# Optimization experiments

Hardware: AMD Instinct MI355X
Metric: run time of the kernel (lower is better)

The kernel has to match this reference:

```python
import jax, jax.numpy as jnp
from jax import lax

D_MODEL = 1024
BATCH = 8
SEQ = 4096
DEPTH = 2
DEC_BATCH = 16
DEC_SEQ = 32
PAST_LEN = 4096

CHUNK = 64
N_MEM = 256
MEM_HEADS = 4
MEM_HEAD_DIM = D_MODEL // MEM_HEADS
D_FF = 2816
LRU_WIDTH = D_MODEL // 2
LRU_BLOCKS = 8
LRU_BLOCK = LRU_WIDTH // LRU_BLOCKS
CONV_WIDTH = 4
LRU_C = 8.0
RET_HEADS = 4
RET_WIDTH = D_MODEL // 2
RET_HEAD_DIM = RET_WIDTH // RET_HEADS
ROPE_BASE = 10000.0
L0_IN = 2 * LRU_WIDTH + 4 * RET_WIDTH
RWKV_HEAD = 64
RWKV_HEADS = D_MODEL // RWKV_HEAD
LORA_W = 64
LORA_A = 64
LORA_G = 128
LN_EPS = 1e-5
RWKV_GN_EPS = 64e-5
ALPHA = (2 * DEPTH) ** 0.25
BETA = (8 * DEPTH) ** -0.25


def layer_norm(x, g, b, eps=LN_EPS):
    xf = x.astype(jnp.float32)
    mu = xf.mean(-1, keepdims=True)
    var = jnp.square(xf - mu).mean(-1, keepdims=True)
    return ((xf - mu) * lax.rsqrt(var + eps) * g + b).astype(x.dtype)


def post_norm(x, sub, g, b):
    return layer_norm(ALPHA * x + sub, g, b)


def swiglu(x, w_up, w_down):
    gate, up = jnp.split(x @ w_up, 2, axis=-1)
    return (jax.nn.silu(gate) * up) @ w_down


def causal_conv(x, buf, w, b):
    T = x.shape[1]
    xpad = jnp.concatenate([buf.astype(x.dtype), x], axis=1)
    y = b + sum(xpad[:, j:j + T] * w[j] for j in range(CONV_WIDTH))
    return y, xpad[:, T:]


def rg_lru(x, h0, w_a, b_a, w_x, b_x, lam):
    B, T, _ = x.shape
    xb = x.reshape(B, T, LRU_BLOCKS, LRU_BLOCK)
    r = jax.nn.sigmoid(jnp.einsum('btgi,gij->btgj', xb, w_a).reshape(B, T, LRU_WIDTH) + b_a)
    i = jax.nn.sigmoid(jnp.einsum('btgi,gij->btgj', xb, w_x).reshape(B, T, LRU_WIDTH) + b_x)
    log_a = -LRU_C * jax.nn.softplus(-lam.astype(jnp.float32)) * r.astype(jnp.float32)
    a = jnp.exp(log_a)
    u = jnp.sqrt(-jnp.expm1(2.0 * log_a)) * (i * x).astype(jnp.float32)
    u = u.at[:, 0].add(a[:, 0] * h0.astype(jnp.float32))

    def combine(c1, c2):
        a1, b1 = c1
        a2, b2 = c2
        return a1 * a2, a2 * b1 + b2

    _, h = lax.associative_scan(combine, (a, u), axis=1)
    return h.astype(x.dtype), h[:, -1].astype(h0.dtype)


def rotary(x, pos):
    half = x.shape[-1] // 2
    inv_freq = ROPE_BASE ** (-jnp.arange(half, dtype=jnp.float32) / half)
    ang = pos.astype(jnp.float32)[:, None] * inv_freq[None, :]
    cos = jnp.cos(ang)[None, :, None, :]
    sin = jnp.sin(ang)[None, :, None, :]
    xf = x.astype(jnp.float32)
    x1, x2 = xf[..., :half], xf[..., half:]
    return jnp.concatenate([x1 * cos - x2 * sin, x1 * sin + x2 * cos], axis=-1)


def retention(q, k, v, s0, chunk):
    B, T, H, dk = q.shape
    dv = v.shape[-1]
    n = T // chunk
    log_g = jnp.log1p(-(2.0 ** (-5.0 - jnp.arange(H, dtype=jnp.float32))))
    qc = q.astype(jnp.float32).reshape(B, n, chunk, H, dk)
    kc = (k.astype(jnp.float32) * dk ** -0.5).reshape(B, n, chunk, H, dk)
    vc = v.astype(jnp.float32).reshape(B, n, chunk, H, dv)
    idx = jnp.arange(chunk, dtype=jnp.float32)
    diff = idx[:, None] - idx[None, :]
    dmask = jnp.where(diff >= 0, jnp.exp(log_g[:, None, None] * jnp.maximum(diff, 0.0)), 0.0)
    scores = jnp.einsum('bnihd,bnjhd->bnhij', qc, kc) * dmask
    inner = jnp.einsum('bnhij,bnjhv->bnihv', scores, vc)
    zeta = jnp.exp(log_g[:, None] * (chunk - 1.0 - idx)[None, :])
    kv_chunk = jnp.einsum('bnjhd,hj,bnjhv->bnhdv', kc, zeta, vc)
    chunk_decay = jnp.exp(log_g * chunk)[None, :, None, None]

    def step(S, kv):
        return chunk_decay * S + kv, S

    s_last, s_prev = lax.scan(step, s0.astype(jnp.float32), jnp.moveaxis(kv_chunk, 1, 0))
    s_prev = jnp.moveaxis(s_prev, 0, 1)
    xi = jnp.exp(log_g[None, :] * (idx[:, None] + 1.0))[:, :, None]
    cross = jnp.einsum('bnihd,bnhdv->bnihv', qc, s_prev) * xi
    return (inner + cross).reshape(B, T, H, dv), s_last


def mixer_ab(x, pos, conv_buf, h0, s0, w_in, conv_w, conv_b, lru_wa, lru_ba, lru_wx, lru_bx,
             lru_lambda, ret_gn_g, ret_gn_b, w_out):
    B, T, _ = x.shape
    xa, ga, q, k, v, g = jnp.split(x @ w_in, 6, axis=-1)
    xc, new_buf = causal_conv(xa, conv_buf, conv_w, conv_b)
    h, h_last = rg_lru(xc, h0, lru_wa, lru_ba, lru_wx, lru_bx, lru_lambda)
    ya = h * jax.nn.gelu(ga)
    q = rotary(q.reshape(B, T, RET_HEADS, RET_HEAD_DIM), pos)
    k = rotary(k.reshape(B, T, RET_HEADS, RET_HEAD_DIM), pos)
    v = v.reshape(B, T, RET_HEADS, RET_HEAD_DIM)
    o, s_last = retention(q, k, v, s0, min(CHUNK, T))
    o = layer_norm(o, ret_gn_g.reshape(RET_HEADS, RET_HEAD_DIM), ret_gn_b.reshape(RET_HEADS, RET_HEAD_DIM))
    yb = o.reshape(B, T, RET_WIDTH).astype(x.dtype) * jax.nn.silu(g)
    y = jnp.concatenate([ya, yb], axis=-1) @ w_out
    return y, (new_buf, h_last, s_last.astype(s0.dtype))


def mixer_c(x, shift_buf, s0, mu, w_rkv, w0, w1, w2, a0, a1, a2, g1, g2, k_k, k_a, r_k,
            gn_g, gn_b, w_out):
    B, T, D = x.shape
    f32 = jnp.float32
    x_prev = jnp.concatenate([shift_buf.astype(x.dtype), x[:, :-1]], axis=1)
    xm = x[None] + (x_prev - x)[None] * mu[:, None, None, :]
    rkv = jnp.einsum('pbtd,pde->pbte', xm[:3], w_rkv)
    r, k, v = rkv[0], rkv[1], rkv[2]
    w = -jax.nn.softplus(-(w0 + jnp.tanh(xm[3] @ w1) @ w2)) - 0.5
    decay = jnp.exp(-jnp.exp(w.astype(f32)))
    iclr = jax.nn.sigmoid(a0 + (xm[4] @ a1) @ a2)
    g = jax.nn.sigmoid(xm[5] @ g1) @ g2
    hs = lambda t: t.reshape(B, T, RWKV_HEADS, RWKV_HEAD).astype(f32)
    r, k, v, decay, iclr = hs(r), hs(k), hs(v), hs(decay), hs(iclr)
    kk = k * k_k.reshape(RWKV_HEADS, RWKV_HEAD)
    kk = kk / jnp.maximum(jnp.linalg.norm(kk, axis=-1, keepdims=True), 1e-12)
    k = k * (1.0 + (iclr - 1.0) * k_a.reshape(RWKV_HEADS, RWKV_HEAD))

    def step(S, inp):
        r_t, w_t, k_t, v_t, kk_t, b_t = inp
        sa = jnp.einsum('bhvk,bhk->bhv', S, -kk_t)
        S = S * w_t[:, :, None, :] + sa[..., None] * b_t[:, :, None, :] + v_t[..., None] * k_t[:, :, None, :]
        return S, jnp.einsum('bhvk,bhk->bhv', S, r_t)

    tm = lambda t: jnp.moveaxis(t, 1, 0)
    s_last, o = lax.scan(step, s0.astype(f32), (tm(r), tm(decay), tm(k), tm(v), tm(kk), tm(kk * iclr)))
    o = jnp.moveaxis(o, 0, 1)
    o = layer_norm(o, gn_g.reshape(RWKV_HEADS, RWKV_HEAD), gn_b.reshape(RWKV_HEADS, RWKV_HEAD), RWKV_GN_EPS)
    o = o + (r * k * r_k).sum(-1, keepdims=True) * v
    y = (o.reshape(B, T, D).astype(x.dtype) * g) @ w_out
    return y, (x[:, -1:].astype(shift_buf.dtype), s_last.astype(s0.dtype))


def cross_attn(x, mem_k, mem_v, w_q, w_o):
    B, T, D = x.shape
    q = (x @ w_q).reshape(B, T, MEM_HEADS, MEM_HEAD_DIM)
    s = jnp.einsum('bthd,bmhd->bhtm', q, mem_k).astype(jnp.float32) * MEM_HEAD_DIM ** -0.5
    p = jax.nn.softmax(s, axis=-1).astype(x.dtype)
    o = jnp.einsum('bhtm,bmhd->bthd', p, mem_v).reshape(B, T, D)
    return o @ w_o


def run_trunk(x, pos, mem_k, mem_v, states, ln_g, ln_b, ffn_up, ffn_down, xa_q, xa_o, mixer_params):
    new_states = []
    for layer in range(DEPTH):
        x = post_norm(x, 0.5 * swiglu(x, ffn_up[layer, 0], ffn_down[layer, 0]), ln_g[layer, 0], ln_b[layer, 0])
        if layer % 2 == 0:
            y, st = mixer_ab(x, pos, *states[layer], *mixer_params[layer])
        else:
            y, st = mixer_c(x, *states[layer], *mixer_params[layer])
        x = post_norm(x, y, ln_g[layer, 1], ln_b[layer, 1])
        x = post_norm(x, cross_attn(x, mem_k[layer], mem_v[layer], xa_q[layer], xa_o[layer]),
                      ln_g[layer, 2], ln_b[layer, 2])
        x = post_norm(x, 0.5 * swiglu(x, ffn_up[layer, 1], ffn_down[layer, 1]), ln_g[layer, 3], ln_b[layer, 3])
        new_states.append(st)
    return x, new_states


def setup_inputs(seed: int = 0) -> dict:
    key = jax.random.key(seed)
    ks = iter(jax.random.split(key, 64))
    f32 = jnp.float32

    def nrm(shape, scale):
        return scale * jax.random.normal(next(ks), shape, f32)

    def uni(shape, lo, hi):
        return jax.random.uniform(next(ks), shape, f32, minval=lo, maxval=hi)

    D = D_MODEL
    lam_p = uni((LRU_WIDTH,), 0.9, 0.999)
    return {
        'x_prompt': nrm((BATCH, SEQ, D), 1.0),
        'x_sample': nrm((DEC_BATCH, DEC_SEQ, D), 1.0),
        'mem_prompt': nrm((BATCH, N_MEM, D), 1.0),
        'state_conv0': nrm((DEC_BATCH, CONV_WIDTH - 1, LRU_WIDTH), 1.0),
        'state_lru0': nrm((DEC_BATCH, LRU_WIDTH), 0.5),
        'state_ret0': nrm((DEC_BATCH, RET_HEADS, RET_HEAD_DIM, RET_HEAD_DIM), 0.5),
        'state_shift1': nrm((DEC_BATCH, 1, D), 1.0),
        'state_wkv1': nrm((DEC_BATCH, RWKV_HEADS, RWKV_HEAD, RWKV_HEAD), 0.5),
        'cache_mem_k': nrm((DEPTH, DEC_BATCH, N_MEM, MEM_HEADS, MEM_HEAD_DIM), 1.0),
        'cache_mem_v': nrm((DEPTH, DEC_BATCH, N_MEM, MEM_HEADS, MEM_HEAD_DIM), 1.0),
        'ln_g': 1.0 + nrm((DEPTH, 4, D), 0.02),
        'ln_b': nrm((DEPTH, 4, D), 0.02),
        'ffn_up': nrm((DEPTH, 2, D, 2 * D_FF), D ** -0.5),
        'ffn_down': nrm((DEPTH, 2, D_FF, D), BETA * D_FF ** -0.5),
        'xa_q': nrm((DEPTH, D, D), D ** -0.5),
        'xa_k': nrm((DEPTH, D, D), D ** -0.5),
        'xa_v': nrm((DEPTH, D, D), D ** -0.5),
        'xa_o': nrm((DEPTH, D, D), BETA * D ** -0.5),
        'l0_w_in': nrm((D, L0_IN), D ** -0.5),
        'l0_conv_w': nrm((CONV_WIDTH, LRU_WIDTH), CONV_WIDTH ** -0.5),
        'l0_conv_b': nrm((LRU_WIDTH,), 0.01),
        'l0_lru_wa': nrm((LRU_BLOCKS, LRU_BLOCK, LRU_BLOCK), LRU_BLOCK ** -0.5),
        'l0_lru_ba': nrm((LRU_WIDTH,), 0.01),
        'l0_lru_wx': nrm((LRU_BLOCKS, LRU_BLOCK, LRU_BLOCK), LRU_BLOCK ** -0.5),
# ... rest of the reference not shown
```

## Files before the change

### kernel.hip

```cpp
#include <hip/hip_runtime.h>
#include <hip/hip_cooperative_groups.h>
#include <cstdio>
#include <cstdint>
namespace cg = cooperative_groups;

#define LAS __attribute__((address_space(3)))
#define DEV __device__ __forceinline__
typedef unsigned short bf16_t;
typedef short bf16x8 __attribute__((ext_vector_type(8)));
typedef float f32x4 __attribute__((ext_vector_type(4)));
typedef unsigned u32x4 __attribute__((ext_vector_type(4)));
typedef unsigned u32x2 __attribute__((ext_vector_type(2)));

constexpr int MTOK = 33280, DM = 1024, MPROMPT = 32768, NTHR = 512;
constexpr int LDS_BYTES = 147456;
#define DBG_C 64
#define DBG_C_RET 64
#define DBG_SCANREP 1
#define DBG_MIXREP 1
#define DBG_GREP 1
#define DBG_SYNCREP 0
#define DBG_LNREP 1
#define DBG_ATTREP 1
#define DBG_PREPREP 1
#define DBG_YSCALE 1.0f
#define DBG_SHSCALE 1.0f
#define DBG_WKVSCALE 1.0f
#define DBG_RETSCALE 1.0f
#define DBG_LRUSCALE 1.0f
#define DBG_CONVSCALE 1.0f
constexpr size_t E_EL = (size_t)MTOK * DM;
constexpr size_t W_UP = 0;
constexpr size_t W_DN = W_UP + (size_t)4 * 5632 * 1024;
constexpr size_t W_XQ = W_DN + (size_t)4 * 1024 * 2816;
constexpr size_t W_XO = W_XQ + (size_t)2 * 1048576;
constexpr size_t W_KV = W_XO + (size_t)2 * 1048576;
constexpr size_t W_IN = W_KV + (size_t)4096 * 1024;
constexpr size_t W_O0 = W_IN + (size_t)3072 * 1024;
constexpr size_t W_P1 = W_O0 + (size_t)1048576;
constexpr size_t W_L2 = W_P1 + (size_t)3328 * 2048;
constexpr size_t W_O1 = W_L2 + (size_t)3072 * 256;
constexpr size_t W_END = W_O1 + (size_t)1048576;
constexpr size_t KV_EL = (size_t)2 * 24 * 256 * 1024;
constexpr size_t WS_KB = W_END * 2;
constexpr size_t WS_VT = WS_KB + KV_EL * 2;
constexpr size_t WS_XB = WS_VT + KV_EL * 2;
constexpr size_t WS_A1 = WS_XB + E_EL * 2;
constexpr size_t WS_A2 = WS_A1 + E_EL * 2;
constexpr size_t WS_A3 = WS_A2 + E_EL * 2;
constexpr size_t WS_A4 = WS_A3 + E_EL * 2;
constexpr size_t WS_HL = WS_A4 + E_EL * 2;
constexpr size_t WS_END = WS_HL + (size_t)MTOK * 256 * 2;
constexpr size_t O_Y = 0, O_MK = 34078720, O_MV = 38273024, O_PCONV = 42467328, O_PLRU = 42479616, O_PRET = 42483712,
                 O_PSHIFT = 43008000, O_PWKV = 43016192, O_SCONV = 43540480, O_SLRU = 43565056, O_SRET = 43573248,
                 O_SSHIFT = 44621824, O_SWKV = 44638208;

struct KP { const float* in[45]; float* out; unsigned char* ws; int ph_lo, ph_hi; };

DEV int ltid() { int t = threadIdx.x; asm volatile("" : "+v"(t)); return t; }
DEV const float* pin(const KP& P, int k) { asm volatile("" : "+s"(k)); return P.in[k]; }
#define PIN(k) pin(P, k)
typedef float f32x2_t __attribute__((ext_vector_type(2)));
typedef __bf16 bf16x2_t __attribute__((ext_vector_type(2)));
DEV unsigned pk2(float lo, float hi) { const f32x2_t v = {lo, hi}; return __builtin_bit_cast(unsigned, __builtin_convertvector(v, bf16x2_t)); }
DEV float bflo(unsigned u) { return __uint_as_float(u << 16); }
DEV float bfhi(unsigned u) { return __uint_as_float(u & 0xffff0000u); }
DEV float bf1(bf16_t b) { return __uint_as_float(((unsigned)b) << 16); }
DEV bf16_t f2bf(float f) { return (bf16_t)(pk2(f, f) & 0xffffu); }
DEV float sigmoidf_(float x) { return __builtin_amdgcn_rcpf(1.f + __expf(-x)); }
DEV float tanhf_(float x) { return 1.f - 2.f / (__expf(2.f * x) + 1.f); }
template <int CTRL> DEV float dppf(float v) { return __builtin_bit_cast(float, __builtin_amdgcn_update_dpp(0, __builtin_bit_cast(int, v), CTRL, 0xf, 0xf, true)); }
DEV float red8(float v) { v += dppf<0xB1>(v); v += dppf<0x4E>(v); v += dppf<0x141>(v); return v; }
DEV float red16(float v) { v = red8(v); v += dppf<0x140>(v); return v; }
DEV float wave_sum(float v) {
#pragma unroll
    for (int o = 1; o < 64; o <<= 1) v += __shfl_xor(v, o);
    return v;
}
DEV void unpack8(u32x4 u, float* f) { f[0] = bflo(u.x); f[1] = bfhi(u.x); f[2] = bflo(u.y); f[3] = bfhi(u.y); f[4] = bflo(u.z); f[5] = bfhi(u.z); f[6] = bflo(u.w); f[7] = bfhi(u.w); }
DEV u32x4 pack8(const float* f) { u32x4 o; o.x = pk2(f[0], f[1]); o.y = pk2(f[2], f[3]); o.z = pk2(f[4], f[5]); o.w = pk2(f[6], f[7]); return o; }
DEV f32x4 mfma16(bf16x8 a, bf16x8 b, f32x4 c) { return __builtin_amdgcn_mfma_f32_16x16x32_bf16(a, b, c, 0, 0, 0); }

namespace pg8 {
constexpr int BM = 256, BK = 64, HALF = 128, HTB = HALF * BK * 2, NXCD = 8, WGM = 8;
DEV int lds_byte(int r, int c) { const int st = (r >> 4) * 2 + (c >> 5), rr = r & 15, cc = c & 31, ob = rr * 64 + cc * 2; return st * 1024 + (ob ^ (((ob >> 9) & 1) << 5)); }
DEV void stage_rc(int b, int& R, int& C) { const int st = b / 1024, sb = b % 1024, swz = sb ^ (((sb >> 9) & 1) << 5); R = (st >> 1) * 16 + swz / 64; C = (st & 1) * 32 + (swz % 64) / 2; }
DEV int perm32(int rho) { const int n = rho >> 4, i = rho & 15; return 8 * (i >> 2) + 4 * n + (i & 3); }
struct Unit { int pm, pn; };
struct Gemm { const bf16_t* A0; const bf16_t* A1; const bf16_t* Bt; int lda, K, nt0, M, N; };
struct StaticOrder {
    int nM, nN, nwg, G, c;
    DEV void init(int M, int N, int G_, int c_) { nM = M / BM; nN = N / BM; nwg = nM * nN; G = G_; c = c_; }
    DEV bool next(int i, Unit& u) const {
        const long L = (long)i * G + c; if (L >= nwg) return false;
        int wgid = (int)L; { const int q = nwg / NXCD, r = nwg % NXCD, xcd = wgid % NXCD, off = wgid / NXCD; wgid = (xcd < r ? xcd * (q + 1) : r * (q + 1) + (xcd - r) * q) + off; }
        const int nig = WGM * nN, gid = wgid / nig, fm = gid * WGM, gsz = (nM - fm) < WGM ? (nM - fm) : WGM;
        u.pm = fm + ((wgid % nig) % gsz); u.pn = (wgid % nig) / gsz; return true;
    }
};

template <class Epi>
DEV void gemm_phase(LAS unsigned char* lds, const Gemm g, const StaticOrder& S, const Epi& E) {
    const int tid = ltid(), wid = __builtin_amdgcn_readfirstlane(tid >> 6), lane = tid & 63, wr = wid >> 2, wc = wid & 3, fr = lane & 15, fq = lane >> 4;
    const int K = g.K, nt = K / BK, lda = g.lda, nt0 = g.nt0;
    unsigned voffA[2], voffB[2];
#pragma unroll
    for (int i = 0; i < 2; ++i) { int R, C; stage_rc(tid * 16 + i * 8192, R, C); const int Rb = (R & ~31) + perm32(R & 31);
        voffA[i] = (unsigned)(R * lda + C) * 2u; voffB[i] = (unsigned)(Rb * K + C) * 2u; }
    const size_t kstep = (size_t)(BK * 2);
    const size_t hstepA = (size_t)HALF * lda * 2, hstepB = (size_t)HALF * K * 2;
    const size_t tstepA = 2 * hstepA, tstepB = 2 * hstepB;
    const unsigned ldsw = (unsigned)wid * 1024u;
    const int aoff = lds_byte(wr * 64 + fr, fq * 8), boff = lds_byte(wc * 32 + fr, fq * 8);
    const char* const gA0 = (const char*)g.A0; const char* const gA1 = (const char*)g.A1 - (size_t)nt0 * kstep;
#define PG8_AK(rowoff, kt) (((kt) < nt0 ? gA0 : gA1) + (rowoff) + (size_t)(kt) * kstep)
#define PG8_SA(b, h) (((b) * 2 + (h)) * HTB)
#define PG8_SB(b, h) ((4 + (b) * 2 + (h)) * HTB)
#define PG8_STAGE(bufoff, gbase, voff) do { _Pragma("unroll") for (int _i = 0; _i < 2; ++_i) \
        __builtin_amdgcn_global_load_lds((const unsigned*)((const char*)(gbase) + (voff)[_i]), (LAS unsigned*)(lds + (bufoff) + ldsw + _i * 8192), 16, 0, 0); } while (0)
#define PG8_LDA(dst, b, h) do { _Pragma("unroll") for (int m = 0; m < 4; ++m) _Pragma("unroll") for (int k = 0; k < 2; ++k) dst[m][k] = *(const LAS bf16x8*)(lds + PG8_SA(b, h) + aoff + m * 2048 + k * 1024); } while (0)
#define PG8_LDB(dst, b, h) do { _Pragma("unroll") for (int n = 0; n < 2; ++n) _Pragma("unroll") for (int k = 0; k < 2; ++k) dst[n][k] = *(const LAS bf16x8*)(lds + PG8_SB(b, h) + boff + n * 2048 + k * 1024); } while (0)
#define PG8_MMA(ai, bj, At, Bt) do { __builtin_amdgcn_s_setprio(1); _Pragma("unroll") for (int m = 0; m < 4; ++m) _Pragma("unroll") for (int n = 0; n < 2; ++n) _Pragma("unroll") for (int k = 0; k < 2; ++k) \
        acc[ai][bj][m][n] = __builtin_amdgcn_mfma_f32_16x16x32_bf16(Bt[n][k], At[m][k], acc[ai][bj][m][n], 0, 0, 0); __builtin_amdgcn_s_setprio(0); } while (0)
#define PG8_WAIT_V(n) asm volatile("s_waitcnt vmcnt(" #n ")" ::: "memory")
#define PG8_WAIT_L(n) asm volatile("s_waitcnt lgkmcnt(" #n ")" ::: "memory")
#define PG8_BAR __builtin_amdgcn_s_barrier()
#define PG8_SCHED __builtin_amdgcn_sched_barrier(0)
    Unit cur, nxt; int ui = 0;
    if (!S.next(0, cur)) return;
    f32x4 acc[2][2][4][2];
#pragma unroll
    for (int a = 0; a < 2; ++a)
#pragma unroll
        for (int b = 0; b < 2; ++b)
#pragma unroll
            for (int m = 0; m < 4; ++m)
#pragma unroll
                for (int n = 0; n < 2; ++n) acc[a][b][m][n] = (f32x4){0.f, 0.f, 0.f, 0.f};
    bf16x8 At[4][2], B0[2][2], B1[2][2];
    size_t cAo = (size_t)cur.pm * tstepA; const char* cB = (const char*)g.Bt + (size_t)cur.pn * tstepB;
    { const char* a0p = PG8_AK(cAo, 0); const char* a1p = PG8_AK(cAo, 1);
      PG8_STAGE(PG8_SB(0, 0), cB, voffB); PG8_STAGE(PG8_SA(0, 0), a0p, voffA); PG8_STAGE(PG8_SB(0, 1), cB + hstepB, voffB); PG8_STAGE(PG8_SA(0, 1), a0p + hstepA, voffA);
      if (wr == 1) PG8_BAR;
      PG8_WAIT_V(4); PG8_BAR;
      PG8_STAGE(PG8_SB(1, 0), cB + kstep, voffB); PG8_STAGE(PG8_SA(1, 0), a1p, voffA); PG8_STAGE(PG8_SB(1, 1), cB + hstepB + kstep, voffB);
      PG8_WAIT_V(6); PG8_BAR; }
    for (;;) {
        const bool has_next = S.next(ui + 1, nxt);
        const size_t nAo = has_next ? (size_t)nxt.pm * tstepA : cAo; const char* nB = has_next ? (const char*)g.Bt + (size_t)nxt.pn * tstepB : cB;
        for (int t = 0; t < nt; t += 2) {
            const bool last = (t == nt - 2);
            const char* a1 = PG8_AK(cAo, t + 1);
            const char* a2 = last ? PG8_AK(nAo, 0) : PG8_AK(cAo, t + 2); const char* b2 = last ? nB : cB + (size_t)(t + 2) * kstep;
            const char* a3 = last ? PG8_AK(nAo, 1) : PG8_AK(cAo, t + 3); const char* b3 = b2 + kstep;
            PG8_LDB(B0, 0, 0); PG8_SCHED; PG8_LDA(At, 0, 0); PG8_STAGE(PG8_SA(1, 1), a1 + hstepA, voffA);
            PG8_WAIT_L(8); PG8_BAR; PG8_WAIT_L(0); PG8_MMA(0, 0, At, B0); PG8_BAR; PG8_SCHED;
            PG8_LDB(B1, 0, 1); PG8_STAGE(PG8_SB(0, 0), b2, voffB);
            PG8_BAR; PG8_WAIT_L(0); PG8_MMA(0, 1, At, B1); PG8_BAR;
            PG8_LDA(At, 0, 1); PG8_STAGE(PG8_SA(0, 0), a2, voffA);
            PG8_BAR; PG8_WAIT_L(0); PG8_MMA(1, 0, At, B0); PG8_BAR; PG8_SCHED;
            PG8_STAGE(PG8_SB(0, 1), b2 + hstepB, voffB);
            PG8_WAIT_V(6); PG8_BAR; PG8_MMA(1, 1, At, B1); PG8_BAR;
            PG8_LDB(B0, 1, 0); PG8_SCHED; PG8_LDA(At, 1, 0); PG8_STAGE(PG8_SA(0, 1), a2 + hstepA, voffA);
            PG8_WAIT_L(8); PG8_BAR; PG8_WAIT_L(0); PG8_MMA(0, 0, At, B0); PG8_BAR; PG8_SCHED;
            PG8_LDB(B1, 1, 1); PG8_STAGE(PG8_SB(1, 0), b3, voffB);
            PG8_BAR; PG8_WAIT_L(0); PG8_MMA(0, 1, At, B1); PG8_BAR;
            PG8_LDA(At, 1, 1); PG8_STAGE(PG8_SA(1, 0), a3, voffA);
            PG8_BAR; PG8_WAIT_L(0); PG8_MMA(1, 0, At, B0); PG8_BAR; PG8_SCHED;
            PG8_STAGE(PG8_SB(1, 1), b3 + hstepB, voffB);
            PG8_WAIT_V(6); PG8_BAR; PG8_MMA(1, 1, At, B1); PG8_BAR;
        }
        E(acc, cur, wr, wc, fr, fq);
        if (!has_next) break;
#pragma unroll
        for (int a = 0; a < 2; ++a)
#pragma unroll
            for (int b = 0; b < 2; ++b)
#pragma unroll
                for (int m = 0; m < 4; ++m)
#pragma unroll
                    for (int n = 0; n < 2; ++n) acc[a][b][m][n] = (f32x4){0.f, 0.f, 0.f, 0.f};
        cur = nxt; cAo = nAo; cB = nB; ++ui;
    }
    PG8_WAIT_V(0);
    if (wr == 0) PG8_BAR;
    PG8_BAR;
#undef PG8_AK
#undef PG8_SA
#undef PG8_SB
#undef PG8_STAGE
#undef PG8_LDA
#undef PG8_LDB
#undef PG8_MMA
#undef PG8_WAIT_V
#undef PG8_WAIT_L
#undef PG8_BAR
#undef PG8_SCHED
}
}

struct EpiP { bf16_t* o0; bf16_t* o1; bf16_t* o2; bf16_t* o3; float* f0; const float* v0; const float* v1; int ldc; float s; };
typedef f32x4 AccT[2][2][4][2];
template <int MODE> struct Epi {
    EpiP p;
    DEV void operator()(const AccT& acc, const pg8::Unit& u, int wr, int wc, int fr, int fq) const {
        const int row0 = u.pm * 256 + wr * 64 + fr;
        const int cl = wc * 32 + 8 * fq;
#pragma unroll
        for (int ai = 0; ai < 2; ++ai)
#pragma unroll
            for (int m = 0; m < 4; ++m) {
                const size_t row = (size_t)(row0 + ai * 128 + m * 16);
                if (MODE == 1) {
                    float h[8];
#pragma unroll
                    for (int n = 0; n < 2; ++n)
#pragma unroll
                        for (int i = 0; i < 4; ++i) { const float gt = acc[ai][0][m][n][i], up = acc[ai][1][m][n][i]; h[n * 4 + i] = gt * sigmoidf_(gt) * up; }
                    *(u32x4*)(p.o0 + row * 2816 + u.pn * 128 + cl) = pack8(h);
                } else {
#pragma unroll
                    for (int bj = 0; bj < 2; ++bj) {
                        float v[8];
#pragma unroll
                        for (int n = 0; n < 2; ++n)
#pragma unroll
                            for (int i = 0; i < 4; ++i) v[n * 4 + i] = acc[ai][bj][m][n][i];
                        const int col = u.pn * 256 + bj * 128 + cl;
                        if (MODE == 0) {
                            *(u32x4*)(p.o0 + row * p.ldc + col) = pack8(v);
                        } else if (MODE == 2) {
                            bf16_t* xp = p.o0 + row * 1024 + col; float x[8]; unpack8(*(const u32x4*)xp, x);
#pragma unroll
                            for (int i = 0; i < 8; ++i) x[i] = 1.41421356237f * x[i] + p.s * v[i];
                            *(u32x4*)xp = pack8(x);
                        } else if (MODE == 3) {
                            if (u.pn < 12) { bf16_t* base = p.o0 + (size_t)(u.pn >> 2) * E_EL;
                                *(u32x4*)(base + row * 1024 + (col & 1023)) = pack8(v);
                            } else { const int c = bj * 128 + cl;
                                if (bj == 1) {
#pragma unroll
                                    for (int i = 0; i < 8; ++i) v[i] = sigmoidf_(v[i]);
                                } else if (wc < 2) {
#pragma unroll
                                    for (int i = 0; i < 8; ++i) v[i] = tanhf_(v[i]);
                                }
                                *(u32x4*)(p.o3 + row * 256 + c) = pack8(v); }
                        } else if (MODE == 4) {
                            const int c = col & 1023;
                            if (u.pn < 4) {
#pragma unroll
                                for (int i = 0; i < 8; ++i) v[i] = 0.60653066f * sigmoidf_(p.v0[c + i] + v[i]);
                                *(u32x4*)(p.o0 + row * 1024 + c) = pack8(v);
                            } else if (u.pn < 8) {
#pragma unroll
                                for (int i = 0; i < 8; ++i) v[i] = sigmoidf_(p.v1[c + i] + v[i]);
                                *(u32x4*)(p.o1 + row * 1024 + c) = pack8(v);
                            } else *(u32x4*)(p.o2 + row * 1024 + c) = pack8(v);
                        } else if (MODE == 5) {
                            const int which = col >> 10, c = col & 1023, l = which & 1;
                            float* fo = p.f0 + (which < 2 ? O_MK : O_MV) + (size_t)l * 2097152 + row * 1024 + c;
                            *(f32x4*)fo = (f32x4){v[0], v[1], v[2], v[3]}; *(f32x4*)(fo + 4) = (f32x4){v[4], v[5], v[6], v[7]};
                            const int b = (int)(row >> 8), mem = (int)(row & 255);
                            if (which < 2) { *(u32x4*)(p.o0 + ((size_t)(l * 24 + b) * 256 + mem) * 1024 + c) = pack8(v); }
                            else { const int hh = c >> 8, d = c & 255; bf16_t* vt = p.o1 + ((size_t)((l * 24 + b) * 4 + hh) * 256 + d) * 256 + mem;
#pragma unroll
                                for (int i = 0; i < 8; ++i) vt[(size_t)i * 256] = f2bf(v[i]); }
                        }
                    }
                }
            }
    }
};

struct GD { pg8::Gemm g; EpiP ep; int mode; int coff; };
DEV void run_gemm(const GD& d, unsigned char* smem) {
    pg8::StaticOrder S; const int G = gridDim.x; S.init(d.g.M, d.g.N, G, (int)((blockIdx.x + d.coff) % G));
    LAS unsigned char* lds = (LAS unsigned char*)smem;
    switch (d.mode) {
        case 0: { Epi<0> e{d.ep}; pg8::gemm_phase(lds, d.g, S, e); } break;
        case 1: { Epi<1> e{d.ep}; pg8::gemm_phase(lds, d.g, S, e); } break;
        case 2: { Epi<2> e{d.ep}; pg8::gemm_phase(lds, d.g, S, e); } break;
        case 3: { Epi<3> e{d.ep}; pg8::gemm_phase(lds, d.g, S, e); } break;
        case 4: { Epi<4> e{d.ep}; pg8::gemm_phase(lds, d.g, S, e); } break;
        default: { Epi<5> e{d.ep}; pg8::gemm_phase(lds, d.g, S, e); } break;
    }
}

struct TcTile { const float* src; bf16_t* dst; const float* mu; int ld, col0, k0, ldd, n0, kd0, smode; };
DEV void tconv_load(const TcTile& t, int tid, f32x4 (&v)[2]) {
#pragma unroll
    for (int i = 0; i < 2; ++i) {
        const int kk = (tid >> 4) + 32 * i, c4 = (tid & 15) * 4;
        v[i] = *(const f32x4*)(t.src + (size_t)(t.k0 + kk) * t.ld + t.col0 + c4);
        float sc = 1.f; if (t.smode) { const float m = t.mu[t.k0 + kk]; sc = (t.smode == 1) ? (1.f - m) : m; }
        v[i] = v[i] * sc;
    }
}
DEV void tconv_put(float* tile, int tid, const f32x4 (&v)[2]) {
#pragma unroll
    for (int i = 0; i < 2; ++i) { const int kk = (tid >> 4) + 32 * i, c4 = (tid & 15) * 4;
        tile[kk * 65 + c4 + 0] = v[i][0]; tile[kk * 65 + c4 + 1] = v[i][1]; tile[kk * 65 + c4 + 2] = v[i][2]; tile[kk * 65 + c4 + 3] = v[i][3]; }
}
DEV void tconv_store(const float* tile, int tid, const TcTile& t) {
    const int nn = tid >> 3, kc = (tid & 7) * 8;
    u32x4 o; o.x = pk2(tile[(kc + 0) * 65 + nn], tile[(kc + 1) * 65 + nn]); o.y = pk2(tile[(kc + 2) * 65 + nn], tile[(kc + 3) * 65 + nn]);
    o.z = pk2(tile[(kc + 4) * 65 + nn], tile[(kc + 5) * 65 + nn]); o.w = pk2(tile[(kc + 6) * 65 + nn], tile[(kc + 7) * 65 + nn]);
    *(u32x4*)(t.dst + (size_t)(t.n0 + nn) * t.ldd + t.kd0 + kc) = o;
}
DEV void tconv_mat(const float* src, int ld, int K, int N, bf16_t* dst, int ldd, int kd0, int cmap, const float* mu, int smode, float* tile, int& base, int vb, int G) {
    const int nkb = K / 64, nt = nkb * (N / 64), tid = ltid();
    const int start = (int)((vb + G - (base % G)) % G);
    for (int t = start; t < nt; t += 2 * G) {
        const int t2 = t + G; const bool has2 = t2 < nt;
        TcTile a, b;
        { const int nb = t / nkb, kb = t % nkb; int col0 = nb * 64;
          if (cmap == 1) { const int pn = nb >> 2, bj = (nb >> 1) & 1, jb = nb & 1; col0 = bj * 2816 + pn * 128 + jb * 64; }
          a = TcTile{src, dst, mu, ld, col0, kb * 64, ldd, nb * 64, kd0 + kb * 64, smode}; }
        { const int tt = has2 ? t2 : t; const int nb = tt / nkb, kb = tt % nkb; int col0 = nb * 64;
          if (cmap == 1) { const int pn = nb >> 2, bj = (nb >> 1) & 1, jb = nb & 1; col0 = bj * 2816 + pn * 128 + jb * 64; }
          b = TcTile{src, dst, mu, ld, col0, kb * 64, ldd, nb * 64, kd0 + kb * 64, smode}; }
        f32x4 va[2], vb2[2];
        tconv_load(a, tid, va); if (has2) tconv_load(b, tid, vb2);
        tconv_put(tile, tid, va); if (has2) tconv_put(tile + 64 * 65, tid, vb2);
        __syncthreads();
        tconv_store(tile, tid, a); if (has2) tconv_store(tile + 64 * 65, tid, b);
        __syncthreads();
    }
    base += nt;
}
DEV void cvt_flat(const float* src, bf16_t* dst, size_t n8, int vb, int G) {
    const size_t stride = (size_t)G * NTHR; size_t i = (size_t)vb * NTHR + ltid();
    for (; i + 3 * stride < n8; i += 4 * stride) {
        f32x4 a[4], b[4];
#pragma unroll
        for (int u = 0; u < 4; ++u) { a[u] = *(const f32x4*)(src + (i + u * stride) * 8); b[u] = *(const f32x4*)(src + (i + u * stride) * 8 + 4); }
#pragma unroll
        for (int u = 0; u < 4; ++u) { u32x4 o; o.x = pk2(a[u][0], a[u][1]); o.y = pk2(a[u][2], a[u][3]); o.z = pk2(b[u][0], b[u][1]); o.w = pk2(b[u][2], b[u][3]);
            *(u32x4*)(dst + (i + u * stride) * 8) = o; }
    }
    for (; i < n8; i += stride) {
        const f32x4 a = *(const f32x4*)(src + i * 8), b = *(const f32x4*)(src + i * 8 + 4);
        u32x4 o; o.x = pk2(a[0], a[1]); o.y = pk2(a[2], a[3]); o.z = pk2(b[0], b[1]); o.w = pk2(b[2], b[3]);
        *(u32x4*)(dst + i * 8) = o;
    }
}
DEV void prep_phase(const KP& P, unsigned char* smem, int part, int vb, int G) {
    float* tile = (float*)smem; bf16_t* W = (bf16_t*)P.ws; int base = 0;
    bf16_t* VT = (bf16_t*)(P.ws + WS_VT); bf16_t* KB = (bf16_t*)(P.ws + WS_KB);
#define TC(...) tconv_mat(__VA_ARGS__, tile, base, vb, G)
    for (int i = 2 * part; i < 2 * part + 2; ++i) TC(PIN(12) + (size_t)i * 1024 * 5632, 5632, 1024, 5632, W + W_UP + (size_t)i * 5632 * 1024, 1024, 0, 1, nullptr, 0);
    for (int i = 2 * part; i < 2 * part + 2; ++i) TC(PIN(13) + (size_t)i * 2816 * 1024, 1024, 2816, 1024, W + W_DN + (size_t)i * 1024 * 2816, 2816, 0, 0, nullptr, 0);
    { const int l = part;
        TC(PIN(14) + (size_t)l * 1048576, 1024, 1024, 1024, W + W_XQ + (size_t)l * 1048576, 1024, 0, 0, nullptr, 0);
        TC(PIN(17) + (size_t)l * 1048576, 1024, 1024, 1024, W + W_XO + (size_t)l * 1048576, 1024, 0, 0, nullptr, 0); }
    if (part == 0) {
        for (int l = 0; l < 2; ++l) {
            TC(PIN(15) + (size_t)l * 1048576, 1024, 1024, 1024, W + W_KV + (size_t)l * 1048576, 1024, 0, 0, nullptr, 0);
            TC(PIN(16) + (size_t)l * 1048576, 1024, 1024, 1024, W + W_KV + (size_t)(2 + l) * 1048576, 1024, 0, 0, nullptr, 0); }
        TC(PIN(18), 3072, 1024, 3072, W + W_IN, 1024, 0, 0, nullptr, 0);
        TC(PIN(28), 1024, 1024, 1024, W + W_O0, 1024, 0, 0, nullptr, 0);
    } else {
        for (int p = 0; p < 3; ++p) {
            TC(PIN(30) + (size_t)p * 1048576, 1024, 1024, 1024, W + W_P1 + (size_t)p * 1024 * 2048, 2048, 0, 0, PIN(29) + p * 1024, 1);
            TC(PIN(30) + (size_t)p * 1048576, 1024, 1024, 1024, W + W_P1 + (size_t)p * 1024 * 2048, 2048, 1024, 0, PIN(29) + p * 1024, 2); }
        TC(PIN(32), 64, 1024, 64, W + W_P1 + (size_t)3072 * 2048, 2048, 0, 0, PIN(29) + 3 * 1024, 1);
        TC(PIN(32), 64, 1024, 64, W + W_P1 + (size_t)3072 * 2048, 2048, 1024, 0, PIN(29) + 3 * 1024, 2);
        TC(PIN(35), 64, 1024, 64, W + W_P1 + (size_t)3136 * 2048, 2048, 0, 0, PIN(29) + 4 * 1024, 1);
        TC(PIN(35), 64, 1024, 64, W + W_P1 + (size_t)3136 * 2048, 2048, 1024, 0, PIN(29) + 4 * 1024, 2);
        TC(PIN(37), 128, 1024, 128, W + W_P1 + (size_t)3200 * 2048, 2048, 0, 0, PIN(29) + 5 * 1024, 1);
        TC(PIN(37), 128, 1024, 128, W + W_P1 + (size_t)3200 * 2048, 2048, 1024, 0, PIN(29) + 5 * 1024, 2);
        TC(PIN(44), 1024, 1024, 1024, W + W_O1, 1024, 0, 0, nullptr, 0);
    }
    for (int j = 64 * part; j < 64 * part + 64; ++j) { const int l = j >> 6, b = (j >> 2) & 15, h = j & 3;
        TC(PIN(9) + (size_t)((l * 16 + b) * 256) * 1024 + h * 256, 1024, 256, 256, VT + (size_t)((l * 24 + 8 + b) * 4 + h) * 65536, 256, 0, 0, nullptr, 0); }
#undef TC
    { const int l = part; cvt_flat(PIN(8) + (size_t)l * 16 * 256 * 1024, KB + (size_t)(l * 24 + 8) * 256 * 1024, (size_t)16 * 256 * 1024 / 8, vb, G); }
    if (part == 0) {
        bf16_t* XB = (bf16_t*)(P.ws + WS_XB);
        cvt_flat(PIN(0), XB, (size_t)MPROMPT * 1024 / 8, vb, G);
        cvt_flat(PIN(1), XB + (size_t)MPROMPT * 1024, (size_t)512 * 1024 / 8, vb, G);
        cvt_flat(PIN(2), (bf16_t*)(P.ws + WS_A4), (size_t)2048 * 1024 / 8, vb, G);
    } else {
        for (int i = vb * NTHR + ltid(); i < 3072 * 32; i += G * NTHR) {
            const int n = i >> 5, kc = (i & 31) * 8; float v[8];
#pragma unroll
            for (int j = 0; j < 8; ++j) { const int k = kc + j; float x = 0.f;
                if (n < 1024) { if (k < 64) x = PIN(33)[(size_t)k * 1024 + n]; }
                else if (n < 2048) { if (k >= 64 && k < 128) x = PIN(36)[(size_t)(k - 64) * 1024 + (n - 1024)]; }
                else { if (k >= 128) x = PIN(38)[(size_t)(k - 128) * 1024 + (n - 2048)]; }
                v[j] = x; }
            *(u32x4*)(W + W_L2 + (size_t)n * 256 + kc) = pack8(v);
        }
    }
}

DEV void ln_phase(bf16_t* X, const float* g, const float* b, bf16_t* Xp, float* outf, const float* shift_in, float* outbase, bool dry) {
    const int lane = ltid() & 63, wave = ltid() >> 6;
    float gg[16], bb[16];
#pragma unroll
    for (int j = 0; j < 8; ++j) { gg[j] = g[lane * 8 + j]; gg[8 + j] = g[512 + lane * 8 + j]; bb[j] = b[lane * 8 + j]; bb[8 + j] = b[512 + lane * 8 + j]; }
    u32x4 na = (u32x4){0u, 0u, 0u, 0u}, nb = na;
    { const int r0 = blockIdx.x * 8 + wave; if (r0 < MTOK) { na = *(const u32x4*)(X + (size_t)r0 * 1024 + lane * 8); nb = *(const u32x4*)(X + (size_t)r0 * 1024 + 512 + lane * 8); } }
    for (int row = blockIdx.x * 8 + wave; row < MTOK; row += gridDim.x * 8) {
        bf16_t* xr = X + (size_t)row * 1024;
        float v[16]; unpack8(na, v); unpack8(nb, v + 8);
        { const int nr = row + gridDim.x * 8; if (nr < MTOK) { na = *(const u32x4*)(X + (size_t)nr * 1024 + lane * 8); nb = *(const u32x4*)(X + (size_t)nr * 1024 + 512 + lane * 8); } }
        float s = 0.f;
#pragma unroll
        for (int j = 0; j < 16; ++j) s += v[j];
        const float mean = wave_sum(s) * (1.f / 1024.f); float s2 = 0.f;
#pragma unroll
        for (int j = 0; j < 16; ++j) { v[j] -= mean; s2 += v[j] * v[j]; }
        const float rstd = rsqrtf(wave_sum(s2) * (1.f / 1024.f) + 1e-5f);
#pragma unroll
        for (int j = 0; j < 16; ++j) v[j] = v[j] * rstd * gg[j] + bb[j];
        const u32x4 o0 = pack8(v), o1 = pack8(v + 8);
        if (!dry) { *(u32x4*)(xr + lane * 8) = o0; *(u32x4*)(xr + 512 + lane * 8) = o1; }
        if (outf) { float* fo = outf + (size_t)row * 1024;
#pragma unroll
            for (int j = 0; j < 16; ++j) v[j] *= DBG_YSCALE;
            *(f32x4*)(fo + lane * 8) = (f32x4){v[0], v[1], v[2], v[3]}; *(f32x4*)(fo + lane * 8 + 4) = (f32x4){v[4], v[5], v[6], v[7]};
            *(f32x4*)(fo + 512 + lane * 8) = (f32x4){v[8], v[9], v[10], v[11]}; *(f32x4*)(fo + 512 + lane * 8 + 4) = (f32x4){v[12], v[13], v[14], v[15]}; }
        if (Xp) {
            int t, T, bidx; const bool prompt = row < MPROMPT;
            if (prompt) { bidx = row >> 12; t = row & 4095; T = 4096; } else { const int r2 = row - MPROMPT; bidx = r2 >> 5; t = r2 & 31; T = 32; }
            if (t + 1 < T) { bf16_t* xn = Xp + (size_t)(row + 1) * 1024; *(u32x4*)(xn + lane * 8) = o0; *(u32x4*)(xn + 512 + lane * 8) = o1; }
            else { float* so = outbase + (prompt ? O_PSHIFT : O_SSHIFT) + (size_t)bidx * 1024;
#pragma unroll
                for (int j = 0; j < 16; ++j) v[j] *= DBG_SHSCALE;
                *(f32x4*)(so + lane * 8) = (f32x4){v[0], v[1], v[2], v[3]}; *(f32x4*)(so + lane * 8 + 4) = (f32x4){v[4], v[5], v[6], v[7]};
                *(f32x4*)(so + 512 + lane * 8) = (f32x4){v[8], v[9], v[10], v[11]}; *(f32x4*)(so + 512 + lane * 8 + 4) = (f32x4){v[12], v[13], v[14], v[15]}; }
            if (t == 0) { bf16_t* x0 = Xp + (size_t)row * 1024; float z[16];
#pragma unroll
                for (int j = 0; j < 8; ++j) { z[j] = prompt ? 0.f : shift_in[(size_t)bidx * 1024 + lane * 8 + j]; z[8 + j] = prompt ? 0.f : shift_in[(size_t)bidx * 1024 + 512 + lane * 8 + j]; }
                *(u32x4*)(x0 + lane * 8) = pack8(z); *(u32x4*)(x0 + 512 + lane * 8) = pack8(z + 8); }
        }
    }
}

DEV void attn_phase(const bf16_t* Q, const bf16_t* KBl, const bf16_t* VTl, bf16_t* AO, unsigned char* smem) {
    const int tid = ltid(), lane = tid & 63, wave = tid >> 6, fr = lane & 15, g = lane >> 4;
    bf16_t* Ks = (bf16_t*)smem;
    bf16_t* Vs = (bf16_t*)(smem + 64 * 264 * 2);
    for (int job = blockIdx.x; job < 1088; job += gridDim.x) {
        int s, h, row0, nvalid;
        if (job < 1024) { s = job >> 7; h = (job >> 5) & 3; row0 = s * 4096 + (job & 31) * 128; nvalid = 128; }
        else { const int j2 = job - 1024; s = 8 + (j2 >> 2); h = j2 & 3; row0 = MPROMPT + (s - 8) * 32; nvalid = 32; }
        const int myrow = wave * 16 + fr; const bool valid = myrow < nvalid;
        const bf16_t* qp = Q + (size_t)(row0 + (valid ? myrow : 0)) * 1024 + h * 256 + g * 8;
        bf16x8 qf[8];
#pragma unroll
        for (int s8 = 0; s8 < 8; ++s8) qf[s8] = *(const bf16x8*)(qp + s8 * 32);
        f32x4 sc[16];
#pragma unroll
        for (int i = 0; i < 16; ++i) sc[i] = (f32x4){0.f, 0.f, 0.f, 0.f};
        const bf16_t* Kg = KBl + (size_t)s * 256 * 1024 + h * 256;
        const bf16_t* Vg = VTl + (size_t)(s * 4 + h) * 65536;
        u32x4 pre[4];
#pragma unroll
        for (int i = 0; i < 4; ++i) { const int ch = tid + i * 512, key = ch >> 5, dc = (ch & 31) * 8; pre[i] = *(const u32x4*)(Kg + (size_t)key * 1024 + dc); }
#pragma unroll
        for (int kt4 = 0; kt4 < 4; ++kt4) {
            __syncthreads();
#pragma unroll
            for (int i = 0; i < 4; ++i) { const int ch = tid + i * 512, key = ch >> 5, dc = (ch & 31) * 8; *(u32x4*)(Ks + key * 264 + dc) = pre[i]; }
            __syncthreads();
            if (kt4 < 3) {
#pragma unroll
                for (int i = 0; i < 4; ++i) { const int ch = tid + i * 512, key = ch >> 5, dc = (ch & 31) * 8; pre[i] = *(const u32x4*)(Kg + (size_t)((kt4 + 1) * 64 + key) * 1024 + dc); }
            } else {
#pragma unroll
                for (int i = 0; i < 4; ++i) { const int ch = tid + i * 512, d = ch >> 3, kc = (ch & 7) * 8; pre[i] = *(const u32x4*)(Vg + (size_t)d * 256 + kc); }
            }
#pragma unroll
            for (int kt = 0; kt < 4; ++kt)
#pragma unroll
                for (int s8 = 0; s8 < 8; ++s8) { const bf16x8 kf = *(const bf16x8*)(Ks + (kt * 16 + fr) * 264 + s8 * 32 + g * 8);
                    sc[kt4 * 4 + kt] = mfma16(kf, qf[s8], sc[kt4 * 4 + kt]); }
        }
        float mx = -3.0e38f;
#pragma unroll
        for (int i = 0; i < 16; ++i)
#pragma unroll
            for (int r = 0; r < 4; ++r) mx = fmaxf(mx, sc[i][r]);
        mx = fmaxf(mx, __shfl_xor(mx, 16)); mx = fmaxf(mx, __shfl_xor(mx, 32));
        float sum = 0.f;
#pragma unroll
        for (int i = 0; i < 16; ++i)
#pragma unroll
            for (int r = 0; r < 4; ++r) { const float pv = exp2f((sc[i][r] - mx) * (0.0625f * 1.44269504f)); sc[i][r] = pv; sum += pv; }
        sum += __shfl_xor(sum, 16); sum += __shfl_xor(sum, 32);
        bf16x8 pf[8];
#pragma unroll
// ... 578 lines not shown
```

Before: 5.960 ms.

## Restructure GEMM main-loop pipeline and simplify weight conversion loops

Reorders the ping-pong GEMM inner loop so both B fragments are loaded together and pairs of MFMA groups are issued between fewer barriers, with revised vmcnt waits. The wave-row barrier staggering moves around the epilogue of each tile. The weight transpose-convert and flat conversion routines drop their two-tile and four-way unrolled batching in favour of simple one-tile-per-iteration loops. This cuts barrier count in the hot GEMM loop but changes how global prefetch overlaps with LDS reads, and it removes memory-level parallelism from the prep conversion.

```diff
diff --git a/kernel.hip b/kernel.hip
--- a/kernel.hip
+++ b/kernel.hip
@@ -140,9 +140,9 @@
     bf16x8 At[4][2], B0[2][2], B1[2][2];
     size_t cAo = (size_t)cur.pm * tstepA; const char* cB = (const char*)g.Bt + (size_t)cur.pn * tstepB;
     { const char* a0p = PG8_AK(cAo, 0); const char* a1p = PG8_AK(cAo, 1);
-      PG8_STAGE(PG8_SB(0, 0), cB, voffB); PG8_STAGE(PG8_SA(0, 0), a0p, voffA); PG8_STAGE(PG8_SB(0, 1), cB + hstepB, voffB); PG8_STAGE(PG8_SA(0, 1), a0p + hstepA, voffA);
+      PG8_STAGE(PG8_SB(0, 0), cB, voffB); PG8_STAGE(PG8_SB(0, 1), cB + hstepB, voffB); PG8_STAGE(PG8_SA(0, 0), a0p, voffA); PG8_STAGE(PG8_SA(0, 1), a0p + hstepA, voffA);
       if (wr == 1) PG8_BAR;
-      PG8_WAIT_V(4); PG8_BAR;
+      PG8_WAIT_V(2); PG8_BAR;
       PG8_STAGE(PG8_SB(1, 0), cB + kstep, voffB); PG8_STAGE(PG8_SA(1, 0), a1p, voffA); PG8_STAGE(PG8_SB(1, 1), cB + hstepB + kstep, voffB);
       PG8_WAIT_V(6); PG8_BAR; }
     for (;;) {
@@ -153,23 +153,16 @@
             const char* a1 = PG8_AK(cAo, t + 1);
             const char* a2 = last ? PG8_AK(nAo, 0) : PG8_AK(cAo, t + 2); const char* b2 = last ? nB : cB + (size_t)(t + 2) * kstep;
             const char* a3 = last ? PG8_AK(nAo, 1) : PG8_AK(cAo, t + 3); const char* b3 = b2 + kstep;
-            PG8_LDB(B0, 0, 0); PG8_SCHED; PG8_LDA(At, 0, 0); PG8_STAGE(PG8_SA(1, 1), a1 + hstepA, voffA);
-            PG8_WAIT_L(8); PG8_BAR; PG8_WAIT_L(0); PG8_MMA(0, 0, At, B0); PG8_BAR; PG8_SCHED;
-            PG8_LDB(B1, 0, 1); PG8_STAGE(PG8_SB(0, 0), b2, voffB);
-            PG8_BAR; PG8_WAIT_L(0); PG8_MMA(0, 1, At, B1); PG8_BAR;
-            PG8_LDA(At, 0, 1); PG8_STAGE(PG8_SA(0, 0), a2, voffA);
-            PG8_BAR; PG8_WAIT_L(0); PG8_MMA(1, 0, At, B0); PG8_BAR; PG8_SCHED;
-            PG8_STAGE(PG8_SB(0, 1), b2 + hstepB, voffB);
-            PG8_WAIT_V(6); PG8_BAR; PG8_MMA(1, 1, At, B1); PG8_BAR;
-            PG8_LDB(B0, 1, 0); PG8_SCHED; PG8_LDA(At, 1, 0); PG8_STAGE(PG8_SA(0, 1), a2 + hstepA, voffA);
-            PG8_WAIT_L(8); PG8_BAR; PG8_WAIT_L(0); PG8_MMA(0, 0, At, B0); PG8_BAR; PG8_SCHED;
-            PG8_LDB(B1, 1, 1); PG8_STAGE(PG8_SB(1, 0), b3, voffB);
-            PG8_BAR; PG8_WAIT_L(0); PG8_MMA(0, 1, At, B1); PG8_BAR;
-            PG8_LDA(At, 1, 1); PG8_STAGE(PG8_SA(1, 0), a3, voffA);
-            PG8_BAR; PG8_WAIT_L(0); PG8_MMA(1, 0, At, B0); PG8_BAR; PG8_SCHED;
-            PG8_STAGE(PG8_SB(1, 1), b3 + hstepB, voffB);
-            PG8_WAIT_V(6); PG8_BAR; PG8_MMA(1, 1, At, B1); PG8_BAR;
-        }
+            PG8_LDB(B0, 0, 0); PG8_LDB(B1, 0, 1); PG8_SCHED; PG8_LDA(At, 0, 0); PG8_STAGE(PG8_SA(1, 1), a1 + hstepA, voffA);
+            PG8_WAIT_V(8); PG8_WAIT_L(0); PG8_BAR; PG8_MMA(0, 0, At, B0); PG8_MMA(0, 1, At, B1); PG8_BAR; PG8_SCHED;
+            PG8_LDA(At, 0, 1); PG8_STAGE(PG8_SB(0, 0), b2, voffB); PG8_STAGE(PG8_SB(0, 1), b2 + hstepB, voffB); PG8_STAGE(PG8_SA(0, 0), a2, voffA);
+            PG8_WAIT_V(8); PG8_WAIT_L(0); PG8_BAR; PG8_MMA(1, 0, At, B0); PG8_MMA(1, 1, At, B1); PG8_BAR; PG8_SCHED;
+            PG8_LDB(B0, 1, 0); PG8_LDB(B1, 1, 1); PG8_SCHED; PG8_LDA(At, 1, 0); PG8_STAGE(PG8_SA(0, 1), a2 + hstepA, voffA);
+            PG8_WAIT_V(8); PG8_WAIT_L(0); PG8_BAR; PG8_MMA(0, 0, At, B0); PG8_MMA(0, 1, At, B1); PG8_BAR; PG8_SCHED;
+            PG8_LDA(At, 1, 1); PG8_STAGE(PG8_SB(1, 0), b3, voffB); PG8_STAGE(PG8_SB(1, 1), b3 + hstepB, voffB); PG8_STAGE(PG8_SA(1, 0), a3, voffA);
+            PG8_WAIT_V(8); PG8_WAIT_L(0); PG8_BAR; PG8_MMA(1, 0, At, B0); PG8_MMA(1, 1, At, B1); PG8_BAR; PG8_SCHED;
+        }
+        if (wr == 0) PG8_BAR;
         E(acc, cur, wr, wc, fr, fq);
         if (!has_next) break;
 #pragma unroll
@@ -181,9 +174,9 @@
 #pragma unroll
                     for (int n = 0; n < 2; ++n) acc[a][b][m][n] = (f32x4){0.f, 0.f, 0.f, 0.f};
         cur = nxt; cAo = nAo; cB = nB; ++ui;
+        if (wr == 1) PG8_BAR;
     }
     PG8_WAIT_V(0);
-    if (wr == 0) PG8_BAR;
     PG8_BAR;
 #undef PG8_AK
 #undef PG8_SA
@@ -287,59 +280,34 @@
     }
 }
 
-struct TcTile { const float* src; bf16_t* dst; const float* mu; int ld, col0, k0, ldd, n0, kd0, smode; };
-DEV void tconv_load(const TcTile& t, int tid, f32x4 (&v)[2]) {
+DEV void tconv_tile(const float* src, int ld, int col0, int k0, bf16_t* dst, int ldd, int n0, int kd0, const float* mu, int smode, float* tile) {
+    const int tid = ltid();
 #pragma unroll
     for (int i = 0; i < 2; ++i) {
         const int kk = (tid >> 4) + 32 * i, c4 = (tid & 15) * 4;
-        v[i] = *(const f32x4*)(t.src + (size_t)(t.k0 + kk) * t.ld + t.col0 + c4);
-        float sc = 1.f; if (t.smode) { const float m = t.mu[t.k0 + kk]; sc = (t.smode == 1) ? (1.f - m) : m; }
-        v[i] = v[i] * sc;
-    }
-}
-DEV void tconv_put(float* tile, int tid, const f32x4 (&v)[2]) {
-#pragma unroll
-    for (int i = 0; i < 2; ++i) { const int kk = (tid >> 4) + 32 * i, c4 = (tid & 15) * 4;
-        tile[kk * 65 + c4 + 0] = v[i][0]; tile[kk * 65 + c4 + 1] = v[i][1]; tile[kk * 65 + c4 + 2] = v[i][2]; tile[kk * 65 + c4 + 3] = v[i][3]; }
-}
-DEV void tconv_store(const float* tile, int tid, const TcTile& t) {
+        const f32x4 v = *(const f32x4*)(src + (size_t)(k0 + kk) * ld + col0 + c4);
+        float sc = 1.f; if (smode) { const float m = mu[k0 + kk]; sc = (smode == 1) ? (1.f - m) : m; }
+        tile[kk * 65 + c4 + 0] = v[0] * sc; tile[kk * 65 + c4 + 1] = v[1] * sc; tile[kk * 65 + c4 + 2] = v[2] * sc; tile[kk * 65 + c4 + 3] = v[3] * sc;
+    }
+    __syncthreads();
     const int nn = tid >> 3, kc = (tid & 7) * 8;
     u32x4 o; o.x = pk2(tile[(kc + 0) * 65 + nn], tile[(kc + 1) * 65 + nn]); o.y = pk2(tile[(kc + 2) * 65 + nn], tile[(kc + 3) * 65 + nn]);
     o.z = pk2(tile[(kc + 4) * 65 + nn], tile[(kc + 5) * 65 + nn]); o.w = pk2(tile[(kc + 6) * 65 + nn], tile[(kc + 7) * 65 + nn]);
-    *(u32x4*)(t.dst + (size_t)(t.n0 + nn) * t.ldd + t.kd0 + kc) = o;
+    *(u32x4*)(dst + (size_t)(n0 + nn) * ldd + kd0 + kc) = o;
+    __syncthreads();
 }
 DEV void tconv_mat(const float* src, int ld, int K, int N, bf16_t* dst, int ldd, int kd0, int cmap, const float* mu, int smode, float* tile, int& base, int vb, int G) {
-    const int nkb = K / 64, nt = nkb * (N / 64), tid = ltid();
+    const int nkb = K / 64, nt = nkb * (N / 64);
     const int start = (int)((vb + G - (base % G)) % G);
-    for (int t = start; t < nt; t += 2 * G) {
-        const int t2 = t + G; const bool has2 = t2 < nt;
-        TcTile a, b;
-        { const int nb = t / nkb, kb = t % nkb; int col0 = nb * 64;
-          if (cmap == 1) { const int pn = nb >> 2, bj = (nb >> 1) & 1, jb = nb & 1; col0 = bj * 2816 + pn * 128 + jb * 64; }
-          a = TcTile{src, dst, mu, ld, col0, kb * 64, ldd, nb * 64, kd0 + kb * 64, smode}; }
-        { const int tt = has2 ? t2 : t; const int nb = tt / nkb, kb = tt % nkb; int col0 = nb * 64;
-          if (cmap == 1) { const int pn = nb >> 2, bj = (nb >> 1) & 1, jb = nb & 1; col0 = bj * 2816 + pn * 128 + jb * 64; }
-          b = TcTile{src, dst, mu, ld, col0, kb * 64, ldd, nb * 64, kd0 + kb * 64, smode}; }
-        f32x4 va[2], vb2[2];
-        tconv_load(a, tid, va); if (has2) tconv_load(b, tid, vb2);
-        tconv_put(tile, tid, va); if (has2) tconv_put(tile + 64 * 65, tid, vb2);
-        __syncthreads();
-        tconv_store(tile, tid, a); if (has2) tconv_store(tile + 64 * 65, tid, b);
-        __syncthreads();
+    for (int t = start; t < nt; t += G) {
+        const int nb = t / nkb, kb = t % nkb; int col0 = nb * 64;
+        if (cmap == 1) { const int pn = nb >> 2, bj = (nb >> 1) & 1, jb = nb & 1; col0 = bj * 2816 + pn * 128 + jb * 64; }
+        tconv_tile(src, ld, col0, kb * 64, dst, ldd, nb * 64, kd0 + kb * 64, mu, smode, tile);
     }
     base += nt;
 }
 DEV void cvt_flat(const float* src, bf16_t* dst, size_t n8, int vb, int G) {
-    const size_t stride = (size_t)G * NTHR; size_t i = (size_t)vb * NTHR + ltid();
-    for (; i + 3 * stride < n8; i += 4 * stride) {
-        f32x4 a[4], b[4];
-#pragma unroll
-        for (int u = 0; u < 4; ++u) { a[u] = *(const f32x4*)(src + (i + u * stride) * 8); b[u] = *(const f32x4*)(src + (i + u * stride) * 8 + 4); }
-#pragma unroll
-        for (int u = 0; u < 4; ++u) { u32x4 o; o.x = pk2(a[u][0], a[u][1]); o.y = pk2(a[u][2], a[u][3]); o.z = pk2(b[u][0], b[u][1]); o.w = pk2(b[u][2], b[u][3]);
-            *(u32x4*)(dst + (i + u * stride) * 8) = o; }
-    }
-    for (; i < n8; i += stride) {
+    for (size_t i = (size_t)vb * NTHR + ltid(); i < n8; i += (size_t)G * NTHR) {
         const f32x4 a = *(const f32x4*)(src + i * 8), b = *(const f32x4*)(src + i * 8 + 4);
         u32x4 o; o.x = pk2(a[0], a[1]); o.y = pk2(a[2], a[3]); o.z = pk2(b[0], b[1]); o.w = pk2(b[2], b[3]);
         *(u32x4*)(dst + i * 8) = o;
```

After: 5.594 ms. -6.1%, faster.
